# Kernel tuning notes

Measured on AMD Instinct MI355X. Metric: run time of the kernel, lower is better.

## Reference

```python
"""Hybrid bidirectional encoder trunk (2 layers), applied with the same weights to two request batches.

Inputs:  x_prompt (BATCH, SEQ, D_MODEL), x_sample (DEC_BATCH, DEC_SEQ, D_MODEL), plus weights.
Outputs: (y_prompt (BATCH, SEQ, D_MODEL), y_sample (DEC_BATCH, DEC_SEQ, D_MODEL)).

Each layer: h += 1/2 SwiGLU(RMSNorm(h)); h += Mixer(RMSNorm(h)); h += 1/2 SwiGLU(RMSNorm(h)).
Even layers: Mixer = [A: dilated sliding-window attention (mixture of dilations, ALiBi) ||
                      B: GQA with per-head RMS-normed q/k and 2-D axial rotary positions],
             one combined input projection, outputs concatenated into one output projection.
Odd layers:  Mixer = C: windowed (+-128) GQA with a learned per-head sink logit and ALiBi.
Final RMSNorm.
"""
import jax, jax.numpy as jnp
from jax import lax
import numpy as np

D_MODEL = 1024
BATCH = 1
SEQ = 16384
DEPTH = 2
DEC_BATCH = 4
DEC_SEQ = 4096

HEAD_DIM = 64
GRID_W = 64
BLOCK = 128
D_FF = 2816
EPS = 1e-6
NEG = -1e30
A_HEADS = 8
A_BRANCHES = ((128, 1), (512, 4), (2048, 16))
B_Q_HEADS = 8
B_KV_HEADS = 2
ROPE_THETA = 10000.0
C_Q_HEADS = 16
C_KV_HEADS = 4
C_WINDOW = 128

N_EVEN = (DEPTH + 1) // 2
N_ODD = DEPTH // 2
A_W = A_HEADS * HEAD_DIM
BQ_W = B_Q_HEADS * HEAD_DIM
BKV_W = B_KV_HEADS * HEAD_DIM
AB_COLS = 3 * A_W + BQ_W + 2 * BKV_W
AB_OUT = A_W + BQ_W
CQ_W = C_Q_HEADS * HEAD_DIM
CKV_W = C_KV_HEADS * HEAD_DIM
C_COLS = CQ_W + 2 * CKV_W


def alibi_slopes(n):
    return jnp.asarray(2.0 ** (-8.0 * (np.arange(n) + 1) / n), dtype=jnp.float32)


def rmsnorm(x, g):
    xf = x.astype(jnp.float32)
    y = xf * lax.rsqrt(jnp.mean(xf * xf, axis=-1, keepdims=True) + EPS)
    return (y * g.astype(jnp.float32)).astype(x.dtype)


def swiglu(x, w1, w3, w2):
    return (jax.nn.silu(x @ w1) * (x @ w3)) @ w2


def dilated_attention(q, k, v, slopes):
    """q,k,v: (B,T,H,Dh). Each branch gathers keys at offsets d*j, |d*j| <= window/2.
    Branch outputs are combined weighted by their softmax denominators."""
    bsz, T, H, Dh = q.shape
    nb = T // BLOCK
    scale = Dh ** -0.5
    offsets = [np.arange(-(w // (2 * d)), w // (2 * d) + 1) * d for (w, d) in A_BRANCHES]
    qb = q.reshape(bsz, nb, BLOCK, H, Dh).swapaxes(0, 1)
    starts = jnp.arange(nb) * BLOCK

    def one_block(args):
        qblk, start = args
        qf = qblk.astype(jnp.float32) * scale
        qpos = start + jnp.arange(BLOCK)
        ms, ls, os_ = [], [], []
        for off in offsets:
            off_j = jnp.asarray(off, dtype=jnp.int32)
            idx = qpos[:, None] + off_j[None, :]
            valid = (idx >= 0) & (idx < T)
            idxc = jnp.clip(idx, 0, T - 1)
            kg = jnp.take(k, idxc, axis=1).astype(jnp.float32)
            vg = jnp.take(v, idxc, axis=1).astype(jnp.float32)
            s = jnp.einsum('bqhd,bqkhd->bhqk', qf, kg)
            s = s - slopes[:, None, None] * jnp.abs(off_j.astype(jnp.float32))[None, None, :]
            s = jnp.where(valid[None, None], s, NEG)
            m = jnp.max(s, axis=-1, keepdims=True)
            p = jnp.exp(s - m)
            l = jnp.sum(p, axis=-1, keepdims=True)
            o = jnp.einsum('bhqk,bqkhd->bhqd', p, vg) / l
            ms.append(m); ls.append(l); os_.append(o)
        m_all = jnp.stack(ms)
        wgt = jnp.exp(m_all - jnp.max(m_all, axis=0, keepdims=True)) * jnp.stack(ls)
        out = jnp.sum(wgt * jnp.stack(os_), axis=0) / jnp.sum(wgt, axis=0)
        return out.transpose(0, 2, 1, 3)

    out = lax.map(one_block, (qb, starts))
    return out.swapaxes(0, 1).reshape(bsz, T, H, Dh)


def axial_rope(T):
    rows = T // GRID_W
    row = jnp.repeat(jnp.arange(rows), GRID_W).astype(jnp.float32)
    col = jnp.tile(jnp.arange(GRID_W), rows).astype(jnp.float32)
    half = HEAD_DIM // 2
    freqs = ROPE_THETA ** (-jnp.arange(0, half, 2, dtype=jnp.float32) / half)
    ang = jnp.concatenate([row[:, None] * freqs, col[:, None] * freqs], axis=-1)
    return jnp.cos(ang)[:, None, :], jnp.sin(ang)[:, None, :]


def apply_rope(x, cos, sin):
    xf = x.astype(jnp.float32)
    x1, x2 = xf[..., 0::2], xf[..., 1::2]
    r = jnp.stack([x1 * cos - x2 * sin, x1 * sin + x2 * cos], axis=-1)
    return r.reshape(xf.shape)


def global_gqa(q, k, v):
    """q: (B,T,Hq,Dh) f32, k,v: (B,T,Hkv,Dh). Dense bidirectional, 128-query blocks."""
    bsz, T, Hq, Dh = q.shape
    Hkv = k.shape[2]
    G = Hq // Hkv
    nb = T // BLOCK
    scale = Dh ** -0.5
    kf = k.astype(jnp.float32)
    vf = v.astype(jnp.float32)
    qb = (q * scale).reshape(bsz, nb, BLOCK, Hkv, G, Dh).swapaxes(0, 1)

    def one_block(qblk):
        s = jnp.einsum('bqhgd,bkhd->bhgqk', qblk, kf)
        p = jax.nn.softmax(s, axis=-1)
        return jnp.einsum('bhgqk,bkhd->bqhgd', p, vf)

    out = lax.map(one_block, qb)
    return out.swapaxes(0, 1).reshape(bsz, T, Hq, Dh)


def banded_sink_gqa(q, k, v, sinks, slopes):
    """q: (B,T,Hq,Dh), k,v: (B,T,Hkv,Dh); |t-s| <= C_WINDOW, ALiBi, per-head sink logit."""
    bsz, T, Hq, Dh = q.shape
    Hkv = k.shape[2]
    G = Hq // Hkv
    nb = T // BLOCK
    scale = Dh ** -0.5
    qb = q.astype(jnp.float32).reshape(bsz, nb, BLOCK, Hkv, G, Dh) * scale

    def band(x):
        xp = jnp.pad(x.astype(jnp.float32), ((0, 0), (BLOCK, BLOCK), (0, 0), (0, 0)))
        xp = xp.reshape(bsz, nb + 2, BLOCK, Hkv, Dh)
        return jnp.concatenate([xp[:, :-2], xp[:, 1:-1], xp[:, 2:]], axis=2)

    kw, vw = band(k), band(v)
    rel = (jnp.arange(3 * BLOCK) - BLOCK)[None, :] - jnp.arange(BLOCK)[:, None]
    kpos = (jnp.arange(nb) * BLOCK)[:, None] + jnp.arange(3 * BLOCK)[None, :] - BLOCK
    valid = (jnp.abs(rel)[None] <= C_WINDOW) & ((kpos >= 0) & (kpos < T))[:, None, :]
    s = jnp.einsum('bnqhgd,bnkhd->bnhgqk', qb, kw)
    s = s - slopes.reshape(Hkv, G)[:, :, None, None] * jnp.abs(rel).astype(jnp.float32)
    s = jnp.where(valid[None, :, None, None], s, NEG)
    sk = sinks.astype(jnp.float32).reshape(Hkv, G)[:, :, None, None]
    m = jnp.maximum(jnp.max(s, axis=-1, keepdims=True), sk)
    p = jnp.exp(s - m)
    denom = jnp.sum(p, axis=-1, keepdims=True) + jnp.exp(sk - m)
    o = jnp.einsum('bnhgqk,bnkhd->bnqhgd', p / denom, vw)
    return o.reshape(bsz, T, Hq, Dh)


def mixer_ab(u, w_in, w_out, q_gain, k_gain):
    bsz, T, _ = u.shape
    proj = u @ w_in
    splits = list(np.cumsum([A_W, A_W, A_W, BQ_W, BKV_W]))
    aq, ak, av, bq, bk, bv = jnp.split(proj, splits, axis=-1)
    shp = lambda t, h: t.reshape(bsz, T, h, HEAD_DIM)
    a_out = dilated_attention(shp(aq, A_HEADS), shp(ak, A_HEADS), shp(av, A_HEADS), alibi_slopes(A_HEADS))
    cos, sin = axial_rope(T)
    bqh = apply_rope(rmsnorm(shp(bq, B_Q_HEADS), q_gain), cos, sin)
    bkh = apply_rope(rmsnorm(shp(bk, B_KV_HEADS), k_gain), cos, sin)
    b_out = global_gqa(bqh, bkh, shp(bv, B_KV_HEADS))
    cat = jnp.concatenate([a_out.reshape(bsz, T, A_W), b_out.reshape(bsz, T, BQ_W)], axis=-1).astype(u.dtype)
    return cat @ w_out


def mixer_c(u, w_in, w_out, sinks):
    bsz, T, _ = u.shape
    proj = u @ w_in
    cq, ck, cv = jnp.split(proj, [CQ_W, CQ_W + CKV_W], axis=-1)
    o = banded_sink_gqa(cq.reshape(bsz, T, C_Q_HEADS, HEAD_DIM), ck.reshape(bsz, T, C_KV_HEADS, HEAD_DIM),
                        cv.reshape(bsz, T, C_KV_HEADS, HEAD_DIM), sinks, alibi_slopes(C_Q_HEADS))
    return o.reshape(bsz, T, CQ_W).astype(u.dtype) @ w_out


def trunk(x, norm_g, ffn_w1, ffn_w3, ffn_w2, ab_w_in, ab_w_out, ab_q_gain, ab_k_gain,
          c_w_in, c_w_out, c_sink, final_g):
    h = x
    for layer in range(DEPTH):
        h = h + 0.5 * swiglu(rmsnorm(h, norm_g[layer, 0]), ffn_w1[layer, 0], ffn_w3[layer, 0], ffn_w2[layer, 0])
        u = rmsnorm(h, norm_g[layer, 1])
        i = layer // 2
        if layer % 2 == 0:
            h = h + mixer_ab(u, ab_w_in[i], ab_w_out[i], ab_q_gain[i], ab_k_gain[i])
        else:
            h = h + mixer_c(u, c_w_in[i], c_w_out[i], c_sink[i])
        h = h + 0.5 * swiglu(rmsnorm(h, norm_g[layer, 2]), ffn_w1[layer, 1], ffn_w3[layer, 1], ffn_w2[layer, 1])
    return rmsnorm(h, final_g)


def setup_inputs(seed: int = 0) -> dict:
    key = jax.random.key(seed)
    ks = jax.random.split(key, 16)
    f32 = jnp.float32
    nrm = lambda k, shape, fan_in: jax.random.normal(k, shape, f32) * (fan_in ** -0.5)
    return {
        "x_prompt": jax.random.normal(ks[0], (BATCH, SEQ, D_MODEL), f32),
        "x_sample": jax.random.normal(ks[1], (DEC_BATCH, DEC_SEQ, D_MODEL), f32),
        "norm_g": 1.0 + 0.01 * jax.random.normal(ks[2], (DEPTH, 3, D_MODEL), f32),
        "ffn_w1": nrm(ks[3], (DEPTH, 2, D_MODEL, D_FF), D_MODEL),
        "ffn_w3": nrm(ks[4], (DEPTH, 2, D_MODEL, D_FF), D_MODEL),
        "ffn_w2": nrm(ks[5], (DEPTH, 2, D_FF, D_MODEL), D_FF),
        "ab_w_in": nrm(ks[6], (N_EVEN, D_MODEL, AB_COLS), D_MODEL),
        "ab_w_out": nrm(ks[7], (N_EVEN, AB_OUT, D_MODEL), AB_OUT),
        "ab_q_gain": 1.0 + 0.01 * jax.random.normal(ks[8], (N_EVEN, HEAD_DIM), f32),
        "ab_k_gain": 1.0 + 0.01 * jax.random.normal(ks[9], (N_EVEN, HEAD_DIM), f32),
        "c_w_in": nrm(ks[10], (N_ODD, D_MODEL, C_COLS), D_MODEL),
        "c_w_out": nrm(ks[11], (N_ODD, CQ_W, D_MODEL), CQ_W),
        "c_sink": jax.random.normal(ks[12], (N_ODD, C_Q_HEADS), f32),
        "final_g": 1.0 + 0.01 * jax.random.normal(ks[13], (D_MODEL,), f32),
    }


def reference(x_prompt, x_sample, norm_g, ffn_w1, ffn_w3, ffn_w2, ab_w_in, ab_w_out, ab_q_gain, ab_k_gain,
              c_w_in, c_w_out, c_sink, final_g):
    y_prompt = trunk(x_prompt, norm_g, ffn_w1, ffn_w3, ffn_w2, ab_w_in, ab_w_out, ab_q_gain, ab_k_gain,
                     c_w_in, c_w_out, c_sink, final_g)
    y_sample = trunk(x_sample, norm_g, ffn_w1, ffn_w3, ffn_w2, ab_w_in, ab_w_out, ab_q_gain, ab_k_gain,
                     c_w_in, c_w_out, c_sink, final_g)
    return (y_prompt, y_sample)
```

## Files before the change

### kernel.hip

```cpp
#include <hip/hip_runtime.h>
#include <hip/hip_cooperative_groups.h>
#include <cstdio>
namespace cg = cooperative_groups;

typedef unsigned short bf16_t;
typedef short bf16x8 __attribute__((ext_vector_type(8)));
typedef float f32x16 __attribute__((ext_vector_type(16)));
#define DI __device__ __forceinline__
#define OPAQUE_TID(v) int v = threadIdx.x; asm volatile("" : "+v"(v))
#define MFMA32(a, b, c) __builtin_amdgcn_mfma_f32_32x32x16_bf16((a), (b), (c), 0, 0, 0)

constexpr int NTOK = 32768, DM = 1024, DFF = 2816;
constexpr int PROMPT_T = 16384, SAMPLE_T = 4096;
constexpr float EPS = 1e-6f;
constexpr float LOG2E = 1.4426950408889634f;

constexpr size_t W_UPA = 0, W_DNA = 5767168, W_UPB = 8650752, W_DNB = 14417920, W_IN = 17301504, W_OUT = 19660800, W_TOTAL = 20709376;

struct Params {
  const float* x_prompt; const float* x_sample; const float* norm_g; const float* w1; const float* w3; const float* w2;
  const float* ab_w_in; const float* ab_w_out; const float* ab_qg; const float* ab_kg;
  const float* c_w_in; const float* c_w_out; const float* c_sink; const float* final_g;
  float* h; bf16_t* wts; bf16_t* xn; bf16_t* big; unsigned* bar;
  int ffn_chunks; int pad;
};

DI bf16_t f2bf(float x) { unsigned u = __float_as_uint(x); u += 0x7fffu + ((u >> 16) & 1u); return (bf16_t)(u >> 16); }
DI float bf2f(bf16_t v) { return __uint_as_float(((unsigned)v) << 16); }
DI float bflo(unsigned u) { return __uint_as_float(u << 16); }
DI float bfhi(unsigned u) { return __uint_as_float(u & 0xffff0000u); }
typedef __bf16 bf16x2_t __attribute__((ext_vector_type(2)));
typedef float f32x2_t __attribute__((ext_vector_type(2)));
DI unsigned pack2(float lo, float hi) { f32x2_t v = {lo, hi}; return __builtin_bit_cast(unsigned, __builtin_convertvector(v, bf16x2_t)); }
DI int crow(int reg, int h) { return (reg & 3) + 8 * (reg >> 2) + 4 * h; }

DI void convert_tile(const float* __restrict__ src, int K, int N, int kt, int nt, bf16_t* __restrict__ dst, int mode, float* lds) {
  OPAQUE_TID(tid);
#pragma unroll 4
  for (int i = 0; i < 8; ++i) { int e = tid + 512 * i; int kk = e >> 6, nn = e & 63; lds[kk * 65 + nn] = src[(size_t)(kt * 64 + kk) * N + nt * 64 + nn]; }
  __syncthreads();
  { const int nn = tid >> 3, kc = tid & 7, n = nt * 64 + nn;
    const int drow = (mode == 0) ? n : ((n >> 7) * 256 + (n & 127) + (mode == 2 ? 128 : 0));
    const float* lp = lds + kc * 8 * 65 + nn;
    uint4 v; v.x = pack2(lp[0], lp[65]); v.y = pack2(lp[130], lp[195]); v.z = pack2(lp[260], lp[325]); v.w = pack2(lp[390], lp[455]);
    *(uint4*)(dst + (size_t)drow * K + kt * 64 + kc * 8) = v; }
  __syncthreads();
}

DI void convert_phase(const Params& p, int layer, float* lds) {
  const int n_in = (layer == 0) ? 2304 : 1536;
  const int t_up = 16 * 44, t_dn = 44 * 16, t_in = 16 * (n_in / 64), t_out = 16 * 16;
  const int total = 4 * t_up + 2 * t_dn + t_in + t_out;
  for (int u = blockIdx.x; u < total; u += gridDim.x) {
    int r = u; const float* src; bf16_t* dst; int K, N, mode;
    if (r < 6 * t_up) {
      int mtx = r / t_up; r -= mtx * t_up; int f = mtx / 3, which = mtx % 3;
      size_t base = (size_t)(layer * 2 + f) * DM * DFF;
      if (which == 0) { src = p.w1 + base; K = DM; N = DFF; mode = 1; dst = p.wts + (f ? W_UPB : W_UPA); }
      else if (which == 1) { src = p.w3 + base; K = DM; N = DFF; mode = 2; dst = p.wts + (f ? W_UPB : W_UPA); }
      else { src = p.w2 + base; K = DFF; N = DM; mode = 0; dst = p.wts + (f ? W_DNB : W_DNA); }
    } else if (r < 6 * t_up + t_in) {
      r -= 6 * t_up; src = (layer == 0) ? p.ab_w_in : p.c_w_in; K = DM; N = n_in; mode = 0; dst = p.wts + W_IN;
    } else {
      r -= 6 * t_up + t_in; src = (layer == 0) ? p.ab_w_out : p.c_w_out; K = DM; N = DM; mode = 0; dst = p.wts + W_OUT;
    }
    const int ntn = N / 64; const int kt = r / ntn, nt = r % ntn;
    convert_tile(src, K, N, kt, nt, dst, mode, lds);
  }
}

DI void norm_phase(const Params& p, int mode, const float* __restrict__ g) {
  OPAQUE_TID(tid);
  const int lane = tid & 63, wave = tid >> 6;
  float4 gv[4];
#pragma unroll
  for (int i = 0; i < 4; ++i) gv[i] = *(const float4*)(g + lane * 4 + 256 * i);
  for (int row = blockIdx.x * 8 + wave; row < NTOK; row += gridDim.x * 8) {
    const float* src = (mode == 0) ? ((row < PROMPT_T) ? p.x_prompt + (size_t)row * DM : p.x_sample + (size_t)(row - PROMPT_T) * DM) : p.h + (size_t)row * DM;
    float4 v[4]; float ss = 0.f;
#pragma unroll
    for (int i = 0; i < 4; ++i) { v[i] = *(const float4*)(src + lane * 4 + 256 * i); ss += v[i].x * v[i].x + v[i].y * v[i].y + v[i].z * v[i].z + v[i].w * v[i].w; }
#pragma unroll
    for (int o = 32; o > 0; o >>= 1) ss += __shfl_xor(ss, o);
    const float r = rsqrtf(ss * (1.0f / DM) + EPS);
#pragma unroll
    for (int i = 0; i < 4; ++i) {
      float4 y; y.x = v[i].x * r * gv[i].x; y.y = v[i].y * r * gv[i].y; y.z = v[i].z * r * gv[i].z; y.w = v[i].w * r * gv[i].w;
      if (mode == 0) *(float4*)(p.h + (size_t)row * DM + lane * 4 + 256 * i) = v[i];
      if (mode == 2) *(float4*)(p.h + (size_t)row * DM + lane * 4 + 256 * i) = y;
      else { uint2 o2; o2.x = pack2(y.x, y.y); o2.y = pack2(y.z, y.w); *(uint2*)(p.xn + (size_t)row * DM + lane * 4 + 256 * i) = o2; }
    }
  }
}

typedef float f32x4 __attribute__((ext_vector_type(4)));
typedef unsigned u32x4 __attribute__((ext_vector_type(4)));
#define PG8_LAS __attribute__((address_space(3)))
constexpr int BM = 256, BK = 64, HALF = 128, HTB = HALF * BK * 2, STAGE_B = 4 * HTB, NXCD = 8, WGM = 8;
DI int lds_byte(int r, int c) { const int st = (r >> 4) * 2 + (c >> 5), rr = r & 15, cc = c & 31, ob = rr * 64 + cc * 2; return st * 1024 + (ob ^ (((ob >> 9) & 1) << 5)); }
DI void stage_rc(int b, int& R, int& C) { const int st = b / 1024, sb = b % 1024, swz = sb ^ (((sb >> 9) & 1) << 5); R = (st >> 1) * 16 + swz / 64; C = (st & 1) * 32 + (swz % 64) / 2; }
DI int perm32(int rho) { const int n = rho >> 4, i = rho & 15; return 8 * (i >> 2) + 4 * n + (i & 3); }
struct Unit { int pm, pn; };
struct StaticOrder {
  int nM, nN, nwg, G, c;
  DI void init(int M, int N, int G_, int c_) { nM = M / BM; nN = N / BM; nwg = nM * nN; G = G_; c = c_; }
  DI bool next(int i, Unit& u) const {
    const long L = (long)i * G + c; if (L >= nwg) return false;
    int wgid = (int)L; { const int q = nwg / NXCD, r = nwg % NXCD, xcd = wgid % NXCD, off = wgid / NXCD; wgid = (xcd < r ? xcd * (q + 1) : r * (q + 1) + (xcd - r) * q) + off; }
    const int nig = WGM * nN, gid = wgid / nig, fm = gid * WGM, gsz = (nM - fm) < WGM ? (nM - fm) : WGM;
    u.pm = fm + ((wgid % nig) % gsz); u.pn = (wgid % nig) / gsz; return true;
  }
};
struct EpiProj {
  static constexpr bool PERM = true;
  bf16_t* O; int ldc;
  DI void init(f32x4 (&acc)[2][2][4][2], const Unit&, int, int, int, int) const {
#pragma unroll
    for (int a = 0; a < 2; ++a)
#pragma unroll
      for (int b = 0; b < 2; ++b)
#pragma unroll
        for (int m = 0; m < 4; ++m)
#pragma unroll
          for (int n = 0; n < 2; ++n) acc[a][b][m][n] = (f32x4){0.f, 0.f, 0.f, 0.f};
  }
  DI void operator()(const f32x4 (&acc)[2][2][4][2], const Unit& u, int wr, int wc, int fr, int fq) const {
    const int row0 = u.pm * BM + wr * 64 + fr, col0 = u.pn * BM + wc * 32 + 8 * fq;
#pragma unroll
    for (int ai = 0; ai < 2; ++ai)
#pragma unroll
      for (int m = 0; m < 4; ++m) { bf16_t* rowp = O + (size_t)(row0 + ai * HALF + m * 16) * ldc + col0;
#pragma unroll
        for (int bj = 0; bj < 2; ++bj) { const f32x4 v0 = acc[ai][bj][m][0], v1 = acc[ai][bj][m][1];
          u32x4 w; w.x = pack2(v0[0], v0[1]); w.y = pack2(v0[2], v0[3]); w.z = pack2(v1[0], v1[1]); w.w = pack2(v1[2], v1[3]);
          *(u32x4*)(rowp + bj * HALF) = w; } }
  }
};
struct EpiUp {
  static constexpr bool PERM = true;
  bf16_t* O;
  DI void init(f32x4 (&acc)[2][2][4][2], const Unit&, int, int, int, int) const {
#pragma unroll
    for (int a = 0; a < 2; ++a)
#pragma unroll
      for (int b = 0; b < 2; ++b)
#pragma unroll
        for (int m = 0; m < 4; ++m)
#pragma unroll
          for (int n = 0; n < 2; ++n) acc[a][b][m][n] = (f32x4){0.f, 0.f, 0.f, 0.f};
  }
  DI void operator()(const f32x4 (&acc)[2][2][4][2], const Unit& u, int wr, int wc, int fr, int fq) const {
    const int row0 = u.pm * BM + wr * 64 + fr, col0 = u.pn * HALF + wc * 32 + 8 * fq;
#pragma unroll
    for (int ai = 0; ai < 2; ++ai)
#pragma unroll
      for (int m = 0; m < 4; ++m) {
        float a[8];
#pragma unroll
        for (int n = 0; n < 2; ++n)
#pragma unroll
          for (int j = 0; j < 4; ++j) { const float u1 = acc[ai][0][m][n][j], u3 = acc[ai][1][m][n][j]; a[4 * n + j] = u1 * u3 * __builtin_amdgcn_rcpf(1.f + __builtin_amdgcn_exp2f(-LOG2E * u1)); }
        u32x4 w; w.x = pack2(a[0], a[1]); w.y = pack2(a[2], a[3]); w.z = pack2(a[4], a[5]); w.w = pack2(a[6], a[7]);
        *(u32x4*)(O + (size_t)(row0 + ai * HALF + m * 16) * DFF + col0) = w; }
  }
};
struct EpiResid {
  static constexpr bool PERM = false;
  float* C; float coef;
  DI void init(f32x4 (&acc)[2][2][4][2], const Unit& u, int wr, int wc, int fr, int fq) const {
    const int row0 = u.pm * BM + wr * 64 + fr, col0 = u.pn * BM + wc * 32 + 4 * fq; const float ic = 1.f / coef;
#pragma unroll
    for (int ai = 0; ai < 2; ++ai)
#pragma unroll
      for (int m = 0; m < 4; ++m) { const float* rowp = C + (size_t)(row0 + ai * HALF + m * 16) * DM + col0;
#pragma unroll
        for (int bj = 0; bj < 2; ++bj)
#pragma unroll
          for (int n = 0; n < 2; ++n) acc[ai][bj][m][n] = *(const f32x4*)(rowp + bj * HALF + n * 16) * ic; }
  }
  DI void operator()(const f32x4 (&acc)[2][2][4][2], const Unit& u, int wr, int wc, int fr, int fq) const {
    const int row0 = u.pm * BM + wr * 64 + fr, col0 = u.pn * BM + wc * 32 + 4 * fq;
#pragma unroll
    for (int ai = 0; ai < 2; ++ai)
#pragma unroll
      for (int m = 0; m < 4; ++m) { float* rowp = C + (size_t)(row0 + ai * HALF + m * 16) * DM + col0;
#pragma unroll
        for (int bj = 0; bj < 2; ++bj)
#pragma unroll
          for (int n = 0; n < 2; ++n) *(f32x4*)(rowp + bj * HALF + n * 16) = acc[ai][bj][m][n] * coef; }
  }
};

template <class Epi>
DI void gemm_phase(const bf16_t* __restrict__ gA, const bf16_t* __restrict__ gBt, int M, int N, int K, const Epi& E, char* lds_generic) {
  PG8_LAS unsigned char* lds = (PG8_LAS unsigned char*)lds_generic;
  OPAQUE_TID(tid);
  const int wid = __builtin_amdgcn_readfirstlane(tid >> 6), lane = tid & 63, wr = wid >> 2, wc = wid & 3, fr = lane & 15, fq = lane >> 4;
  const int nt = K / BK;
  StaticOrder S; S.init(M, N, gridDim.x, blockIdx.x);
  unsigned voffA[2], voffB[2];
#pragma unroll
  for (int i = 0; i < 2; ++i) { int R, C; stage_rc(tid * 16 + i * 8192, R, C); const int Rb = Epi::PERM ? ((R & ~31) + perm32(R & 31)) : R;
    voffA[i] = (unsigned)(R * K + C) * 2u; voffB[i] = (unsigned)(Rb * K + C) * 2u; }
  const size_t kstep = (size_t)(BK * 2);
  const size_t hstep = (size_t)HALF * K * 2;
  const size_t tstep = 2 * hstep;
  const unsigned ldsw = (unsigned)wid * 1024u;
  const int aoff = lds_byte(wr * 64 + fr, fq * 8), boff = lds_byte(wc * 32 + fr, fq * 8);
#define PG8_SA(b, h) (((b) * 2 + (h)) * HTB)
#define PG8_SB(b, h) ((4 + (b) * 2 + (h)) * HTB)
#define PG8_STAGE(bufoff, gbase, voff) do { _Pragma("unroll") for (int _i = 0; _i < 2; ++_i) \
    __builtin_amdgcn_global_load_lds((const unsigned*)((const char*)(gbase) + (voff)[_i]), (PG8_LAS unsigned*)(lds + (bufoff) + ldsw + _i * 8192), 16, 0, 0); } while (0)
#define PG8_LDA(dst, b, h) do { _Pragma("unroll") for (int m = 0; m < 4; ++m) _Pragma("unroll") for (int k = 0; k < 2; ++k) dst[m][k] = *(const PG8_LAS bf16x8*)(lds + PG8_SA(b, h) + aoff + m * 2048 + k * 1024); } while (0)
#define PG8_LDB(dst, b, h) do { _Pragma("unroll") for (int n = 0; n < 2; ++n) _Pragma("unroll") for (int k = 0; k < 2; ++k) dst[n][k] = *(const PG8_LAS bf16x8*)(lds + PG8_SB(b, h) + boff + n * 2048 + k * 1024); } while (0)
#define PG8_MMA(ai, bj, At, Bt) do { __builtin_amdgcn_s_setprio(1); _Pragma("unroll") for (int m = 0; m < 4; ++m) _Pragma("unroll") for (int n = 0; n < 2; ++n) _Pragma("unroll") for (int k = 0; k < 2; ++k) \
    acc[ai][bj][m][n] = __builtin_amdgcn_mfma_f32_16x16x32_bf16(Bt[n][k], At[m][k], acc[ai][bj][m][n], 0, 0, 0); __builtin_amdgcn_s_setprio(0); } while (0)
#define PG8_WAIT_V(n) asm volatile("s_waitcnt vmcnt(" #n ")" ::: "memory")
#define PG8_WAIT_L(n) asm volatile("s_waitcnt lgkmcnt(" #n ")" ::: "memory")
#define PG8_BAR __builtin_amdgcn_s_barrier()
#define PG8_SCHED __builtin_amdgcn_sched_barrier(0)
  Unit cur, nxt; int ui = 0;
  if (!S.next(0, cur)) return;
  f32x4 acc[2][2][4][2];
  E.init(acc, cur, wr, wc, fr, fq);
  bf16x8 At[4][2], B0[2][2], B1[2][2];
  const char* cA = (const char*)gA + (size_t)cur.pm * tstep; const char* cB = (const char*)gBt + (size_t)cur.pn * tstep;
  PG8_STAGE(PG8_SB(0, 0), cB, voffB); PG8_STAGE(PG8_SA(0, 0), cA, voffA); PG8_STAGE(PG8_SB(0, 1), cB + hstep, voffB); PG8_STAGE(PG8_SA(0, 1), cA + hstep, voffA);
  if (wr == 1) PG8_BAR;
  PG8_WAIT_V(4); PG8_BAR;
  PG8_STAGE(PG8_SB(1, 0), cB + kstep, voffB); PG8_STAGE(PG8_SA(1, 0), cA + kstep, voffA); PG8_STAGE(PG8_SB(1, 1), cB + hstep + kstep, voffB);
  PG8_WAIT_V(6); PG8_BAR;
  for (;;) {
    const bool has_next = S.next(ui + 1, nxt);
    const char* nA = has_next ? (const char*)gA + (size_t)nxt.pm * tstep : cA; const char* nB = has_next ? (const char*)gBt + (size_t)nxt.pn * tstep : cB;
    for (int t = 0; t < nt; t += 2) {
      const bool last = (t == nt - 2);
      const char* a1 = cA + (size_t)(t + 1) * kstep;
      const char* a2 = last ? nA : cA + (size_t)(t + 2) * kstep; const char* b2 = last ? nB : cB + (size_t)(t + 2) * kstep;
      const char* a3 = a2 + kstep; const char* b3 = b2 + kstep;
      PG8_LDB(B0, 0, 0); PG8_SCHED; PG8_LDA(At, 0, 0); PG8_STAGE(PG8_SA(1, 1), a1 + hstep, voffA);
      PG8_WAIT_L(8); PG8_BAR; PG8_WAIT_L(0); PG8_MMA(0, 0, At, B0); PG8_BAR; PG8_SCHED;
      PG8_LDB(B1, 0, 1); PG8_STAGE(PG8_SB(0, 0), b2, voffB);
      PG8_BAR; PG8_WAIT_L(0); PG8_MMA(0, 1, At, B1); PG8_BAR;
      PG8_LDA(At, 0, 1); PG8_STAGE(PG8_SA(0, 0), a2, voffA);
      PG8_BAR; PG8_WAIT_L(0); PG8_MMA(1, 0, At, B0); PG8_BAR; PG8_SCHED;
      PG8_STAGE(PG8_SB(0, 1), b2 + hstep, voffB);
      PG8_WAIT_V(6); PG8_BAR; PG8_MMA(1, 1, At, B1); PG8_BAR;
      PG8_LDB(B0, 1, 0); PG8_SCHED; PG8_LDA(At, 1, 0); PG8_STAGE(PG8_SA(0, 1), a2 + hstep, voffA);
      PG8_WAIT_L(8); PG8_BAR; PG8_WAIT_L(0); PG8_MMA(0, 0, At, B0); PG8_BAR; PG8_SCHED;
      PG8_LDB(B1, 1, 1); PG8_STAGE(PG8_SB(1, 0), b3, voffB);
      PG8_BAR; PG8_WAIT_L(0); PG8_MMA(0, 1, At, B1); PG8_BAR;
      PG8_LDA(At, 1, 1); PG8_STAGE(PG8_SA(1, 0), a3, voffA);
      PG8_BAR; PG8_WAIT_L(0); PG8_MMA(1, 0, At, B0); PG8_BAR; PG8_SCHED;
      PG8_STAGE(PG8_SB(1, 1), b3 + hstep, voffB);
      PG8_WAIT_V(6); PG8_BAR; PG8_MMA(1, 1, At, B1); PG8_BAR;
    }
    E(acc, cur, wr, wc, fr, fq);
    if (!has_next) break;
    E.init(acc, nxt, wr, wc, fr, fq);
    cur = nxt; cA = nA; cB = nB; ++ui;
  }
  PG8_WAIT_V(0);
  if (wr == 0) PG8_BAR;
  PG8_BAR;
#undef PG8_SA
#undef PG8_SB
#undef PG8_STAGE
#undef PG8_LDA
#undef PG8_LDB
#undef PG8_MMA
#undef PG8_WAIT_V
#undef PG8_WAIT_L
#undef PG8_BAR
#undef PG8_SCHED
}

DI void bprep_phase(const Params& p) {
  OPAQUE_TID(tid);
  const int pi = tid & 31, tl = tid >> 5;
  const float fr = exp2f(-(float)((pi & 15) * 2) * (1.0f / 32.0f) * 13.287712379549449f);
  const float qg0 = p.ab_qg[2 * pi], qg1 = p.ab_qg[2 * pi + 1], kg0 = p.ab_kg[2 * pi], kg1 = p.ab_kg[2 * pi + 1];
  for (int t = blockIdx.x * 16 + tl; t < NTOK; t += gridDim.x * 16) {
    const int pos = (t < PROMPT_T) ? t : ((t - PROMPT_T) & (SAMPLE_T - 1));
    const float ang = (float)((pi < 16) ? (pos >> 6) : (pos & 63)) * fr;
    const float cs = __cosf(ang), sn = __sinf(ang);
    unsigned* rowp = (unsigned*)(p.big + (size_t)t * 2304);
#pragma unroll
    for (int hd = 0; hd < 10; ++hd) {
      const int col = (hd < 8) ? (1536 + hd * 64) : (2048 + (hd - 8) * 64);
      unsigned u = rowp[(col >> 1) + pi];
      float x1 = bflo(u), x2 = bfhi(u);
      float ss = x1 * x1 + x2 * x2;
#pragma unroll
      for (int o = 16; o > 0; o >>= 1) ss += __shfl_xor(ss, o);
      const float r = rsqrtf(ss * (1.0f / 64.0f) + EPS);
      x1 = x1 * r * ((hd < 8) ? qg0 : kg0); x2 = x2 * r * ((hd < 8) ? qg1 : kg1);
      rowp[(col >> 1) + pi] = pack2(x1 * cs - x2 * sn, x1 * sn + x2 * cs);
// ... 108 lines not shown
      for (int r = 0; r < 16; ++r) { s[nq][0][r] = 0.f; s[nq][1][r] = 0.f; }
#pragma unroll
    for (int ks = 0; ks < 4; ++ks) {
      const bf16x8 k0 = *(const bf16x8*)(kb_ + ks * 2048), k1 = *(const bf16x8*)(kb_ + ks * 2048 + 512);
#pragma unroll
      for (int nq = 0; nq < NQ; ++nq) { s[nq][0] = MFMA32(k0, qf[nq][ks], s[nq][0]); s[nq][1] = MFMA32(k1, qf[nq][ks], s[nq][1]); }
    }
  };
  auto SM = [&](int kt) {
#pragma unroll
    for (int nq = 0; nq < NQ; ++nq) {
      f32x16& s0 = s[nq][0]; f32x16& s1 = s[nq][1];
      float mx = -1e30f;
      if (MODE == 1) {
      } else if (MODE == 0) {
        const float* tb = (const float*)(lds + TAB_OFF) + (kt * 64 + 4 * hh - (q0w + 32 * nq + r32) + TAB_ZERO);
#pragma unroll
        for (int r = 0; r < 16; ++r) {
          const float va = fmaf(s0[r], C2, tb[(r & 3) + 8 * (r >> 2)]), vb = fmaf(s1[r], C2, tb[(r & 3) + 8 * (r >> 2) + 32]);
          s0[r] = va; s1[r] = vb; mx = fmaxf(mx, fmaxf(va, vb));
        }
      } else {
        const float* tb = (const float*)(lds + TAB_OFF) + (wave & 3) * 384 + (kt * 64 + 4 * hh - (q0w + 32 * nq + r32) + 192);
#pragma unroll
        for (int r = 0; r < 16; ++r) {
          const float va = fmaf(s0[r], C2, tb[(r & 3) + 8 * (r >> 2)]), vb = fmaf(s1[r], C2, tb[(r & 3) + 8 * (r >> 2) + 32]);
          s0[r] = va; s1[r] = vb; mx = fmaxf(mx, fmaxf(va, vb));
        }
      }
      float mn;
      if (MODE == 1) {
        mn = sink2;
      } else {
        mx = fmaxf(mx, __shfl_xor(mx, 32));
        mn = fmaxf(m2[nq], mx);
        if (__any(mn > m2[nq])) {
          const float alpha = __builtin_amdgcn_exp2f(m2[nq] - mn);
          l[nq] *= alpha;
#pragma unroll
          for (int r = 0; r < 16; ++r) { o[nq][0][r] *= alpha; o[nq][1][r] *= alpha; }
        }
        m2[nq] = mn;
      }
      float ls = 0.f;
#pragma unroll
      for (int r = 0; r < 16; ++r) {
        float pa, pb;
        if (MODE == 1) { pa = __builtin_amdgcn_exp2f(fmaf(s0[r], C2, -mn)); pb = __builtin_amdgcn_exp2f(fmaf(s1[r], C2, -mn)); }
        else { pa = __builtin_amdgcn_exp2f(s0[r] - mn); pb = __builtin_amdgcn_exp2f(s1[r] - mn); }
        s0[r] = pa; s1[r] = pb; ls += pa + pb;
      }
      l[nq] += ls;
#pragma unroll
      for (int ks = 0; ks < 4; ++ks) {
        uint4 t4;
        const int rb = 8 * (ks & 1);
        if (ks < 2) { t4.x = pack2(s0[rb], s0[rb + 1]); t4.y = pack2(s0[rb + 2], s0[rb + 3]); t4.z = pack2(s0[rb + 4], s0[rb + 5]); t4.w = pack2(s0[rb + 6], s0[rb + 7]); }
        else { t4.x = pack2(s1[rb], s1[rb + 1]); t4.y = pack2(s1[rb + 2], s1[rb + 3]); t4.z = pack2(s1[rb + 4], s1[rb + 5]); t4.w = pack2(s1[rb + 6], s1[rb + 7]); }
        pf[nq][ks] = __builtin_bit_cast(bf16x8, t4);
      }
    }
  };
  auto PV = [&](int slot) {
    const char* vb_ = lds + slot * 16384 + vfo;
#pragma unroll
    for (int ks = 0; ks < 4; ++ks) {
      const s16x4 a0 = vtr(vb_ + ks * 1024), a1 = vtr(vb_ + ks * 1024 + 512);
      const s16x4 b0 = vtr(vb_ + 4096 + ks * 1024), b1 = vtr(vb_ + 4096 + ks * 1024 + 512);
      const bf16x8 v0 = __builtin_shufflevector(a0, a1, 0, 1, 2, 3, 4, 5, 6, 7);
      const bf16x8 v1 = __builtin_shufflevector(b0, b1, 0, 1, 2, 3, 4, 5, 6, 7);
#pragma unroll
      for (int nq = 0; nq < NQ; ++nq) { o[nq][0] = MFMA32(v0, pf[nq][ks], o[nq][0]); o[nq][1] = MFMA32(v1, pf[nq][ks], o[nq][1]); }
    }
  };
  int slot = 0, sp = 0;
// ... 99 lines not shown
  nloc = mine > 0u ? mine : 1u; nx = cnt > 0u ? cnt : 1u;
}
DI void xcd_barrier(const XcdBarrier& b) {
  asm volatile("s_waitcnt vmcnt(0)" ::: "memory");
  __syncthreads();
  if (threadIdx.x == 0) {
    unsigned* bar = b.bar;
    __builtin_amdgcn_s_waitcnt(0);
    unsigned nloc = b.st[0], nx = b.st[1];
    if (nloc == 0u) { xcd_barrier_complete(bar, b.x, nloc, nx); b.st[0] = nloc; b.st[1] = nx; }
    const unsigned old = xb_add(&bar[XB_XSUB(b.x)], 1u);
    const unsigned gen = old / nloc;
    if (old + 1u == (gen + 1u) * nloc) {
      __builtin_amdgcn_fence(__ATOMIC_RELEASE, "agent");
      asm volatile("s_waitcnt vmcnt(0)" ::: "memory");
      const unsigned og = xb_add(&bar[XB_TOP], 1u);
      const unsigned tg = og / nx;
      if (og + 1u == (tg + 1u) * nx) xb_add(&bar[XB_TOPGEN], 1u);
      else XB_SPIN(xb_ld(&bar[XB_TOPGEN]) == tg, bar);
      __builtin_amdgcn_fence(__ATOMIC_ACQUIRE, "agent");
      xb_add(&bar[XB_XGEN(b.x)], 1u);
      asm volatile("s_waitcnt vmcnt(0)" ::: "memory");
    } else {
      XB_SPIN(xb_ld(&bar[XB_XGEN(b.x)]) == gen, bar);
      __builtin_amdgcn_fence(__ATOMIC_ACQUIRE, "agent");
      asm volatile("s_waitcnt vmcnt(0)" ::: "memory");
    }
  }
  __syncthreads();
}

__global__ void __launch_bounds__(512) fwd_megakernel(Params p) {
  cg::grid_group grid = cg::this_grid();
  __shared__ __attribute__((aligned(1024))) char lds[2 * STAGE_B + 16];
  volatile unsigned* bst = (volatile unsigned*)(lds + 2 * STAGE_B);
  if (threadIdx.x < 2) bst[threadIdx.x] = 0u;
  __syncthreads();
  XcdBarrier xb; xb.bar = p.bar; xb.x = xb_xcc_id(); xb.st = bst;
  if (threadIdx.x == 0) (void)xb_add(&p.bar[XB_XCNT(xb.x)], 1u);
  convert_phase(p, 0, (float*)lds);
  norm_phase(p, 0, p.norm_g);
  grid.sync();
  for (int layer = 0; layer < 2; ++layer) {
    for (int f = 0; f < 2; ++f) {
      if (f == 1) {
        if (layer == 0) gemm_phase(p.xn, p.wts + W_IN, NTOK, 2304, DM, EpiProj{p.big, 2304}, lds);
        else gemm_phase(p.xn, p.wts + W_IN, NTOK, 1536, DM, EpiProj{p.big, 1536}, lds);
        xcd_barrier(xb);
        if (layer == 0) {
          bprep_phase(p);
          xcd_barrier(xb);
          attn_phase_l0(p, lds);
        } else {
          attn_phase_l1(p, lds);
        }
        xcd_barrier(xb);
        gemm_phase(p.xn, p.wts + W_OUT, NTOK, DM, DM, EpiResid{p.h, 1.0f}, lds);
        xcd_barrier(xb);
        norm_phase(p, 1, p.norm_g + (layer * 3 + 2) * DM);
        xcd_barrier(xb);
      }
      const int rows = NTOK / p.ffn_chunks;
      for (int c = 0; c < p.ffn_chunks; ++c) {
        gemm_phase(p.xn + (size_t)c * rows * DM, p.wts + (f ? W_UPB : W_UPA), rows, 2 * DFF, DM, EpiUp{p.big}, lds);
        xcd_barrier(xb);
        gemm_phase(p.big, p.wts + (f ? W_DNB : W_DNA), rows, DM, DFF, EpiResid{p.h + (size_t)c * rows * DM, 0.5f}, lds);
        xcd_barrier(xb);
      }
      if (f == 0) { norm_phase(p, 1, p.norm_g + (layer * 3 + 1) * DM); xcd_barrier(xb); }
    }
    if (layer == 0) { convert_phase(p, 1, (float*)lds); norm_phase(p, 1, p.norm_g + 3 * DM); xcd_barrier(xb); }
  }
  norm_phase(p, 2, p.final_g);
}

extern "C" void kernel_launch(void* const* d_in, const int* in_sizes, int n_in, void* d_out, int out_size, void* d_ws, size_t ws_size, hipStream_t stream) {
  static int grid_blocks = 0;
  if (!grid_blocks) {
    int dev = 0, cus = 0, per_cu = 0;
    hipGetDevice(&dev);
    hipDeviceGetAttribute(&cus, hipDeviceAttributeMultiprocessorCount, dev);
    hipOccupancyMaxActiveBlocksPerMultiprocessor(&per_cu, fwd_megakernel, 512, 0);
    if (per_cu > 1) per_cu = 1;
    if (per_cu < 1) per_cu = 1;
    grid_blocks = cus * per_cu;
  }
  Params p{};
  p.x_prompt = (const float*)d_in[0]; p.x_sample = (const float*)d_in[1]; p.norm_g = (const float*)d_in[2];
  p.w1 = (const float*)d_in[3]; p.w3 = (const float*)d_in[4]; p.w2 = (const float*)d_in[5];
  p.ab_w_in = (const float*)d_in[6]; p.ab_w_out = (const float*)d_in[7]; p.ab_qg = (const float*)d_in[8]; p.ab_kg = (const float*)d_in[9];
  p.c_w_in = (const float*)d_in[10]; p.c_w_out = (const float*)d_in[11]; p.c_sink = (const float*)d_in[12]; p.final_g = (const float*)d_in[13];
  p.h = (float*)d_out;
  char* ws = (char*)d_ws;
  const size_t MiB = 1024 * 1024;
  p.wts = (bf16_t*)ws;
  p.xn = (bf16_t*)(ws + 40 * MiB);
  p.big = (bf16_t*)(ws + 104 * MiB);
  p.bar = (unsigned*)(ws + 280 * MiB);
  p.ffn_chunks = (ws_size >= 280 * MiB + 65536) ? 1 : 2;
  if (p.ffn_chunks == 2) p.bar = (unsigned*)(ws + 250 * MiB);
  hipMemsetAsync(p.bar, 0, XCD_BAR_WORDS * sizeof(unsigned), stream);
  p.pad = 0;
  void* args[] = {&p};
  hipError_t e = hipLaunchCooperativeKernel((void*)fwd_megakernel, dim3(grid_blocks), dim3(512), args, 0, stream);
  if (e != hipSuccess) fprintf(stderr, "cooperative launch failed: %s (grid %d)\n", hipGetErrorString(e), grid_blocks);
}
```

Baseline: 4.183 ms.

## Fold RMSNorm into GEMM epilogues via per-row sum-of-squares and gain-prescaled weights

New measurement: 3.890 ms. 7.0% less time.

```diff
diff --git a/kernel.hip b/kernel.hip
--- a/kernel.hip
+++ b/kernel.hip
@@ -21,7 +21,7 @@
   const float* x_prompt; const float* x_sample; const float* norm_g; const float* w1; const float* w3; const float* w2;
   const float* ab_w_in; const float* ab_w_out; const float* ab_qg; const float* ab_kg;
   const float* c_w_in; const float* c_w_out; const float* c_sink; const float* final_g;
-  float* h; bf16_t* wts; bf16_t* xn; bf16_t* big; unsigned* bar;
+  float* h; bf16_t* wts; bf16_t* xn; bf16_t* big; unsigned* bar; float* ssq; bf16_t* h16;
   int ffn_chunks; int pad;
 };
 
@@ -34,10 +34,10 @@
 DI unsigned pack2(float lo, float hi) { f32x2_t v = {lo, hi}; return __builtin_bit_cast(unsigned, __builtin_convertvector(v, bf16x2_t)); }
 DI int crow(int reg, int h) { return (reg & 3) + 8 * (reg >> 2) + 4 * h; }
 
-DI void convert_tile(const float* __restrict__ src, int K, int N, int kt, int nt, bf16_t* __restrict__ dst, int mode, float* lds) {
+DI void convert_tile(const float* __restrict__ src, int K, int N, int kt, int nt, bf16_t* __restrict__ dst, int mode, const float* __restrict__ g, float* lds) {
   OPAQUE_TID(tid);
 #pragma unroll 4
-  for (int i = 0; i < 8; ++i) { int e = tid + 512 * i; int kk = e >> 6, nn = e & 63; lds[kk * 65 + nn] = src[(size_t)(kt * 64 + kk) * N + nt * 64 + nn]; }
+  for (int i = 0; i < 8; ++i) { int e = tid + 512 * i; int kk = e >> 6, nn = e & 63; lds[kk * 65 + nn] = src[(size_t)(kt * 64 + kk) * N + nt * 64 + nn] * (g ? g[kt * 64 + kk] : 1.f); }
   __syncthreads();
   { const int nn = tid >> 3, kc = tid & 7, n = nt * 64 + nn;
     const int drow = (mode == 0) ? n : ((n >> 7) * 256 + (n & 127) + (mode == 2 ? 128 : 0));
@@ -52,44 +52,54 @@
   const int t_up = 16 * 44, t_dn = 44 * 16, t_in = 16 * (n_in / 64), t_out = 16 * 16;
   const int total = 4 * t_up + 2 * t_dn + t_in + t_out;
   for (int u = blockIdx.x; u < total; u += gridDim.x) {
-    int r = u; const float* src; bf16_t* dst; int K, N, mode;
+    int r = u; const float* src; bf16_t* dst; int K, N, mode; const float* g = nullptr;
     if (r < 6 * t_up) {
       int mtx = r / t_up; r -= mtx * t_up; int f = mtx / 3, which = mtx % 3;
       size_t base = (size_t)(layer * 2 + f) * DM * DFF;
-      if (which == 0) { src = p.w1 + base; K = DM; N = DFF; mode = 1; dst = p.wts + (f ? W_UPB : W_UPA); }
-      else if (which == 1) { src = p.w3 + base; K = DM; N = DFF; mode = 2; dst = p.wts + (f ? W_UPB : W_UPA); }
+      if (which == 0) { src = p.w1 + base; K = DM; N = DFF; mode = 1; dst = p.wts + (f ? W_UPB : W_UPA); g = p.norm_g + (layer * 3 + (f ? 2 : 0)) * DM; }
+      else if (which == 1) { src = p.w3 + base; K = DM; N = DFF; mode = 2; dst = p.wts + (f ? W_UPB : W_UPA); g = p.norm_g + (layer * 3 + (f ? 2 : 0)) * DM; }
       else { src = p.w2 + base; K = DFF; N = DM; mode = 0; dst = p.wts + (f ? W_DNB : W_DNA); }
     } else if (r < 6 * t_up + t_in) {
-      r -= 6 * t_up; src = (layer == 0) ? p.ab_w_in : p.c_w_in; K = DM; N = n_in; mode = 0; dst = p.wts + W_IN;
+      r -= 6 * t_up; src = (layer == 0) ? p.ab_w_in : p.c_w_in; K = DM; N = n_in; mode = 0; dst = p.wts + W_IN; g = p.norm_g + (layer * 3 + 1) * DM;
     } else {
       r -= 6 * t_up + t_in; src = (layer == 0) ? p.ab_w_out : p.c_w_out; K = DM; N = DM; mode = 0; dst = p.wts + W_OUT;
     }
     const int ntn = N / 64; const int kt = r / ntn, nt = r % ntn;
-    convert_tile(src, K, N, kt, nt, dst, mode, lds);
-  }
-}
-
-DI void norm_phase(const Params& p, int mode, const float* __restrict__ g) {
+    convert_tile(src, K, N, kt, nt, dst, mode, g, lds);
+  }
+}
+
+DI void init_phase(const Params& p) {
+  OPAQUE_TID(tid);
+  const int lane = tid & 63, wave = tid >> 6;
+  for (int row = blockIdx.x * 8 + wave; row < NTOK; row += gridDim.x * 8) {
+    const float* src = (row < PROMPT_T) ? p.x_prompt + (size_t)row * DM : p.x_sample + (size_t)(row - PROMPT_T) * DM;
+    float ss = 0.f;
+#pragma unroll
+    for (int i = 0; i < 4; ++i) { const float4 v = *(const float4*)(src + lane * 4 + 256 * i); ss += v.x * v.x + v.y * v.y + v.z * v.z + v.w * v.w;
+      uint2 o2; o2.x = pack2(v.x, v.y); o2.y = pack2(v.z, v.w); *(uint2*)(p.h16 + (size_t)row * DM + lane * 4 + 256 * i) = o2; }
+#pragma unroll
+    for (int o = 32; o > 0; o >>= 1) ss += __shfl_xor(ss, o);
+    if (lane < 16) p.ssq[(size_t)row * 16 + lane] = (lane == 0) ? ss : 0.f;
+  }
+}
+DI void final_norm_phase(const Params& p) {
   OPAQUE_TID(tid);
   const int lane = tid & 63, wave = tid >> 6;
   float4 gv[4];
 #pragma unroll
-  for (int i = 0; i < 4; ++i) gv[i] = *(const float4*)(g + lane * 4 + 256 * i);
+  for (int i = 0; i < 4; ++i) gv[i] = *(const float4*)(p.final_g + lane * 4 + 256 * i);
   for (int row = blockIdx.x * 8 + wave; row < NTOK; row += gridDim.x * 8) {
-    const float* src = (mode == 0) ? ((row < PROMPT_T) ? p.x_prompt + (size_t)row * DM : p.x_sample + (size_t)(row - PROMPT_T) * DM) : p.h + (size_t)row * DM;
     float4 v[4]; float ss = 0.f;
 #pragma unroll
-    for (int i = 0; i < 4; ++i) { v[i] = *(const float4*)(src + lane * 4 + 256 * i); ss += v[i].x * v[i].x + v[i].y * v[i].y + v[i].z * v[i].z + v[i].w * v[i].w; }
+    for (int i = 0; i < 4; ++i) { const uint2 u = *(const uint2*)(p.xn + (size_t)row * DM + lane * 4 + 256 * i);
+      v[i].x = bflo(u.x); v[i].y = bfhi(u.x); v[i].z = bflo(u.y); v[i].w = bfhi(u.y); ss += v[i].x * v[i].x + v[i].y * v[i].y + v[i].z * v[i].z + v[i].w * v[i].w; }
 #pragma unroll
     for (int o = 32; o > 0; o >>= 1) ss += __shfl_xor(ss, o);
     const float r = rsqrtf(ss * (1.0f / DM) + EPS);
 #pragma unroll
-    for (int i = 0; i < 4; ++i) {
-      float4 y; y.x = v[i].x * r * gv[i].x; y.y = v[i].y * r * gv[i].y; y.z = v[i].z * r * gv[i].z; y.w = v[i].w * r * gv[i].w;
-      if (mode == 0) *(float4*)(p.h + (size_t)row * DM + lane * 4 + 256 * i) = v[i];
-      if (mode == 2) *(float4*)(p.h + (size_t)row * DM + lane * 4 + 256 * i) = y;
-      else { uint2 o2; o2.x = pack2(y.x, y.y); o2.y = pack2(y.z, y.w); *(uint2*)(p.xn + (size_t)row * DM + lane * 4 + 256 * i) = o2; }
-    }
+    for (int i = 0; i < 4; ++i) { float4 y; y.x = v[i].x * r * gv[i].x; y.y = v[i].y * r * gv[i].y; y.z = v[i].z * r * gv[i].z; y.w = v[i].w * r * gv[i].w;
+      *(float4*)(p.h + (size_t)row * DM + lane * 4 + 256 * i) = y; }
   }
 }
 
@@ -111,83 +121,79 @@
     u.pm = fm + ((wgid % nig) % gsz); u.pn = (wgid % nig) / gsz; return true;
   }
 };
+constexpr int RT_OFF = 8 * HTB + 64;
+DI void acc_zero(f32x4 (&acc)[2][2][4][2]) {
+#pragma unroll
+  for (int a = 0; a < 2; ++a)
+#pragma unroll
+    for (int b = 0; b < 2; ++b)
+#pragma unroll
+      for (int m = 0; m < 4; ++m)
+#pragma unroll
+        for (int n = 0; n < 2; ++n) acc[a][b][m][n] = (f32x4){0.f, 0.f, 0.f, 0.f};
+}
 struct EpiProj {
-  static constexpr bool PERM = true;
-  bf16_t* O; int ldc;
-  DI void init(f32x4 (&acc)[2][2][4][2], const Unit&, int, int, int, int) const {
-#pragma unroll
-    for (int a = 0; a < 2; ++a)
-#pragma unroll
-      for (int b = 0; b < 2; ++b)
-#pragma unroll
-        for (int m = 0; m < 4; ++m)
-#pragma unroll
-          for (int n = 0; n < 2; ++n) acc[a][b][m][n] = (f32x4){0.f, 0.f, 0.f, 0.f};
-  }
-  DI void operator()(const f32x4 (&acc)[2][2][4][2], const Unit& u, int wr, int wc, int fr, int fq) const {
+  static constexpr bool PERM = true, NEEDS_R = true;
+  bf16_t* O; int ldc; const float* ssq;
+  DI void init(f32x4 (&acc)[2][2][4][2], const Unit&, int, int, int, int) const { acc_zero(acc); }
+  DI void operator()(const f32x4 (&acc)[2][2][4][2], const Unit& u, int wr, int wc, int fr, int fq, const PG8_LAS float* rt) const {
     const int row0 = u.pm * BM + wr * 64 + fr, col0 = u.pn * BM + wc * 32 + 8 * fq;
 #pragma unroll
     for (int ai = 0; ai < 2; ++ai)
 #pragma unroll
-      for (int m = 0; m < 4; ++m) { bf16_t* rowp = O + (size_t)(row0 + ai * HALF + m * 16) * ldc + col0;
-#pragma unroll
-        for (int bj = 0; bj < 2; ++bj) { const f32x4 v0 = acc[ai][bj][m][0], v1 = acc[ai][bj][m][1];
+      for (int m = 0; m < 4; ++m) { bf16_t* rowp = O + (size_t)(row0 + ai * HALF + m * 16) * ldc + col0; const float r = rt[ai * HALF + wr * 64 + m * 16 + fr];
+#pragma unroll
+        for (int bj = 0; bj < 2; ++bj) { const f32x4 v0 = acc[ai][bj][m][0] * r, v1 = acc[ai][bj][m][1] * r;
           u32x4 w; w.x = pack2(v0[0], v0[1]); w.y = pack2(v0[2], v0[3]); w.z = pack2(v1[0], v1[1]); w.w = pack2(v1[2], v1[3]);
           *(u32x4*)(rowp + bj * HALF) = w; } }
   }
 };
 struct EpiUp {
-  static constexpr bool PERM = true;
-  bf16_t* O;
-  DI void init(f32x4 (&acc)[2][2][4][2], const Unit&, int, int, int, int) const {
-#pragma unroll
-    for (int a = 0; a < 2; ++a)
-#pragma unroll
-      for (int b = 0; b < 2; ++b)
-#pragma unroll
-        for (int m = 0; m < 4; ++m)
-#pragma unroll
-          for (int n = 0; n < 2; ++n) acc[a][b][m][n] = (f32x4){0.f, 0.f, 0.f, 0.f};
-  }
-  DI void operator()(const f32x4 (&acc)[2][2][4][2], const Unit& u, int wr, int wc, int fr, int fq) const {
+  static constexpr bool PERM = true, NEEDS_R = true;
+  bf16_t* O; const float* ssq;
+  DI void init(f32x4 (&acc)[2][2][4][2], const Unit&, int, int, int, int) const { acc_zero(acc); }
+  DI void operator()(const f32x4 (&acc)[2][2][4][2], const Unit& u, int wr, int wc, int fr, int fq, const PG8_LAS float* rt) const {
     const int row0 = u.pm * BM + wr * 64 + fr, col0 = u.pn * HALF + wc * 32 + 8 * fq;
 #pragma unroll
     for (int ai = 0; ai < 2; ++ai)
 #pragma unroll
       for (int m = 0; m < 4; ++m) {
+        const float r = rt[ai * HALF + wr * 64 + m * 16 + fr];
         float a[8];
 #pragma unroll
         for (int n = 0; n < 2; ++n)
 #pragma unroll
-          for (int j = 0; j < 4; ++j) { const float u1 = acc[ai][0][m][n][j], u3 = acc[ai][1][m][n][j]; a[4 * n + j] = u1 * u3 * __builtin_amdgcn_rcpf(1.f + __builtin_amdgcn_exp2f(-LOG2E * u1)); }
+          for (int j = 0; j < 4; ++j) { const float u1 = acc[ai][0][m][n][j] * r, u3 = acc[ai][1][m][n][j] * r; a[4 * n + j] = u1 * u3 * __builtin_amdgcn_rcpf(1.f + __builtin_amdgcn_exp2f(-LOG2E * u1)); }
         u32x4 w; w.x = pack2(a[0], a[1]); w.y = pack2(a[2], a[3]); w.z = pack2(a[4], a[5]); w.w = pack2(a[6], a[7]);
         *(u32x4*)(O + (size_t)(row0 + ai * HALF + m * 16) * DFF + col0) = w; }
   }
 };
 struct EpiResid {
-  static constexpr bool PERM = false;
-  float* C; float coef;
+  static constexpr bool PERM = true, NEEDS_R = false;
+  const bf16_t* src; bf16_t* dst; float coef; float* ssq;
   DI void init(f32x4 (&acc)[2][2][4][2], const Unit& u, int wr, int wc, int fr, int fq) const {
-    const int row0 = u.pm * BM + wr * 64 + fr, col0 = u.pn * BM + wc * 32 + 4 * fq; const float ic = 1.f / coef;
+    const int row0 = u.pm * BM + wr * 64 + fr, col0 = u.pn * BM + wc * 32 + 8 * fq; const float ic = 1.f / coef;
 #pragma unroll
     for (int ai = 0; ai < 2; ++ai)
 #pragma unroll
-      for (int m = 0; m < 4; ++m) { const float* rowp = C + (size_t)(row0 + ai * HALF + m * 16) * DM + col0;
-#pragma unroll
-        for (int bj = 0; bj < 2; ++bj)
-#pragma unroll
-          for (int n = 0; n < 2; ++n) acc[ai][bj][m][n] = *(const f32x4*)(rowp + bj * HALF + n * 16) * ic; }
-  }
-  DI void operator()(const f32x4 (&acc)[2][2][4][2], const Unit& u, int wr, int wc, int fr, int fq) const {
-    const int row0 = u.pm * BM + wr * 64 + fr, col0 = u.pn * BM + wc * 32 + 4 * fq;
+      for (int m = 0; m < 4; ++m) { const bf16_t* rowp = src + (size_t)(row0 + ai * HALF + m * 16) * DM + col0;
+#pragma unroll
+        for (int bj = 0; bj < 2; ++bj) { const u32x4 w = *(const u32x4*)(rowp + bj * HALF);
+          acc[ai][bj][m][0] = (f32x4){bflo(w.x), bfhi(w.x), bflo(w.y), bfhi(w.y)} * ic; acc[ai][bj][m][1] = (f32x4){bflo(w.z), bfhi(w.z), bflo(w.w), bfhi(w.w)} * ic; } }
+  }
+  DI void operator()(const f32x4 (&acc)[2][2][4][2], const Unit& u, int wr, int wc, int fr, int fq, const PG8_LAS float*) const {
+    const int row0 = u.pm * BM + wr * 64 + fr, col0 = u.pn * BM + wc * 32 + 8 * fq;
 #pragma unroll
     for (int ai = 0; ai < 2; ++ai)
 #pragma unroll
-      for (int m = 0; m < 4; ++m) { float* rowp = C + (size_t)(row0 + ai * HALF + m * 16) * DM + col0;
-#pragma unroll
-        for (int bj = 0; bj < 2; ++bj)
-#pragma unroll
-          for (int n = 0; n < 2; ++n) *(f32x4*)(rowp + bj * HALF + n * 16) = acc[ai][bj][m][n] * coef; }
+      for (int m = 0; m < 4; ++m) { const int row = row0 + ai * HALF + m * 16; bf16_t* rowp = dst + (size_t)row * DM + col0; float ss = 0.f;
+#pragma unroll
+        for (int bj = 0; bj < 2; ++bj) { const f32x4 v0 = acc[ai][bj][m][0] * coef, v1 = acc[ai][bj][m][1] * coef;
+          ss += v0[0] * v0[0] + v0[1] * v0[1] + v0[2] * v0[2] + v0[3] * v0[3] + v1[0] * v1[0] + v1[1] * v1[1] + v1[2] * v1[2] + v1[3] * v1[3];
+          u32x4 w; w.x = pack2(v0[0], v0[1]); w.y = pack2(v0[2], v0[3]); w.z = pack2(v1[0], v1[1]); w.w = pack2(v1[2], v1[3]);
+          *(u32x4*)(rowp + bj * HALF) = w; }
+        ss += __shfl_xor(ss, 16); ss += __shfl_xor(ss, 32);
+        if (fq == 0) ssq[(size_t)row * 16 + u.pn * 4 + wc] = ss; }
   }
 };
 
@@ -223,6 +229,11 @@
   if (!S.next(0, cur)) return;
   f32x4 acc[2][2][4][2];
   E.init(acc, cur, wr, wc, fr, fq);
+#define PG8_RTAB(unit, buf) do { if constexpr (Epi::NEEDS_R) { const int rr_ = tid >> 1, hf_ = tid & 1; \
+    const float4* sp_ = (const float4*)(E.ssq + (size_t)((unit).pm * BM + rr_) * 16 + hf_ * 8); const float4 a_ = sp_[0], b_ = sp_[1]; \
+    float ss_ = a_.x + a_.y + a_.z + a_.w + b_.x + b_.y + b_.z + b_.w; ss_ += __shfl_xor(ss_, 1); \
+    if (!hf_) ((PG8_LAS float*)(lds + RT_OFF))[(buf) * 256 + rr_] = rsqrtf(ss_ * (1.0f / DM) + EPS); } } while (0)
+  PG8_RTAB(cur, 0);
   bf16x8 At[4][2], B0[2][2], B1[2][2];
   const char* cA = (const char*)gA + (size_t)cur.pm * tstep; const char* cB = (const char*)gBt + (size_t)cur.pn * tstep;
   PG8_STAGE(PG8_SB(0, 0), cB, voffB); PG8_STAGE(PG8_SA(0, 0), cA, voffA); PG8_STAGE(PG8_SB(0, 1), cB + hstep, voffB); PG8_STAGE(PG8_SA(0, 1), cA + hstep, voffA);
@@ -255,14 +266,16 @@
       PG8_STAGE(PG8_SB(1, 1), b3 + hstep, voffB);
       PG8_WAIT_V(6); PG8_BAR; PG8_MMA(1, 1, At, B1); PG8_BAR;
     }
-    E(acc, cur, wr, wc, fr, fq);
+    E(acc, cur, wr, wc, fr, fq, (const PG8_LAS float*)(lds + RT_OFF) + (ui & 1) * 256);
     if (!has_next) break;
     E.init(acc, nxt, wr, wc, fr, fq);
+    PG8_RTAB(nxt, (ui + 1) & 1);
     cur = nxt; cA = nA; cB = nB; ++ui;
   }
   PG8_WAIT_V(0);
   if (wr == 0) PG8_BAR;
   PG8_BAR;
+#undef PG8_RTAB
 #undef PG8_SA
 #undef PG8_SB
 #undef PG8_STAGE
@@ -437,15 +450,16 @@
       if (MODE == 1) {
         mn = sink2;
       } else {
-        mx = fmaxf(mx, __shfl_xor(mx, 32));
-        mn = fmaxf(m2[nq], mx);
-        if (__any(mn > m2[nq])) {
+        if (__any(mx > m2[nq] + 8.f)) {
+          mx = fmaxf(mx, __shfl_xor(mx, 32));
+          mn = fmaxf(m2[nq], mx);
           const float alpha = __builtin_amdgcn_exp2f(m2[nq] - mn);
           l[nq] *= alpha;
 #pragma unroll
           for (int r = 0; r < 16; ++r) { o[nq][0][r] *= alpha; o[nq][1][r] *= alpha; }
+          m2[nq] = mn;
         }
-        m2[nq] = mn;
+        mn = m2[nq];
       }
       float ls = 0.f;
 #pragma unroll
@@ -611,20 +625,20 @@
 
 __global__ void __launch_bounds__(512) fwd_megakernel(Params p) {
   cg::grid_group grid = cg::this_grid();
-  __shared__ __attribute__((aligned(1024))) char lds[2 * STAGE_B + 16];
-  volatile unsigned* bst = (volatile unsigned*)(lds + 2 * STAGE_B);
+  __shared__ __attribute__((aligned(1024))) char lds[8 * HTB + 64 + 2048];
+  volatile unsigned* bst = (volatile unsigned*)(lds + 8 * HTB);
   if (threadIdx.x < 2) bst[threadIdx.x] = 0u;
   __syncthreads();
   XcdBarrier xb; xb.bar = p.bar; xb.x = xb_xcc_id(); xb.st = bst;
   if (threadIdx.x == 0) (void)xb_add(&p.bar[XB_XCNT(xb.x)], 1u);
   convert_phase(p, 0, (float*)lds);
-  norm_phase(p, 0, p.norm_g);
+  init_phase(p);
   grid.sync();
   for (int layer = 0; layer < 2; ++layer) {
     for (int f = 0; f < 2; ++f) {
       if (f == 1) {
-        if (layer == 0) gemm_phase(p.xn, p.wts + W_IN, NTOK, 2304, DM, EpiProj{p.big, 2304}, lds);
-        else gemm_phase(p.xn, p.wts + W_IN, NTOK, 1536, DM, EpiProj{p.big, 1536}, lds);
+        if (layer == 0) gemm_phase(p.h16, p.wts + W_IN, NTOK, 2304, DM, EpiProj{p.big, 2304, p.ssq}, lds);
+        else gemm_phase(p.h16, p.wts + W_IN, NTOK, 1536, DM, EpiProj{p.big, 1536, p.ssq}, lds);
         xcd_barrier(xb);
         if (layer == 0) {
           bprep_phase(p);
@@ -634,23 +648,22 @@
           attn_phase_l1(p, lds);
         }
         xcd_barrier(xb);
-        gemm_phase(p.xn, p.wts + W_OUT, NTOK, DM, DM, EpiResid{p.h, 1.0f}, lds);
-        xcd_barrier(xb);
-        norm_phase(p, 1, p.norm_g + (layer * 3 + 2) * DM);
+        gemm_phase(p.xn, p.wts + W_OUT, NTOK, DM, DM, EpiResid{p.h16, p.h16, 1.0f, p.ssq}, lds);
         xcd_barrier(xb);
       }
       const int rows = NTOK / p.ffn_chunks;
+      const bool last = (layer == 1 && f == 1);
       for (int c = 0; c < p.ffn_chunks; ++c) {
-        gemm_phase(p.xn + (size_t)c * rows * DM, p.wts + (f ? W_UPB : W_UPA), rows, 2 * DFF, DM, EpiUp{p.big}, lds);
+        const size_t ro = (size_t)c * rows;
+        gemm_phase(p.h16 + ro * DM, p.wts + (f ? W_UPB : W_UPA), rows, 2 * DFF, DM, EpiUp{p.big, p.ssq + ro * 16}, lds);
         xcd_barrier(xb);
-        gemm_phase(p.big, p.wts + (f ? W_DNB : W_DNA), rows, DM, DFF, EpiResid{p.h + (size_t)c * rows * DM, 0.5f}, lds);
+        gemm_phase(p.big, p.wts + (f ? W_DNB : W_DNA), rows, DM, DFF, EpiResid{p.h16 + ro * DM, (last ? p.xn : p.h16) + ro * DM, 0.5f, p.ssq + ro * 16}, lds);
         xcd_barrier(xb);
       }
-      if (f == 0) { norm_phase(p, 1, p.norm_g + (layer * 3 + 1) * DM); xcd_barrier(xb); }
-    }
-    if (layer == 0) { convert_phase(p, 1, (float*)lds); norm_phase(p, 1, p.norm_g + 3 * DM); xcd_barrier(xb); }
-  }
-  norm_phase(p, 2, p.final_g);
+    }
+    if (layer == 0) { convert_phase(p, 1, (float*)lds); xcd_barrier(xb); }
+  }
+  final_norm_phase(p);
 }
 
 extern "C" void kernel_launch(void* const* d_in, const int* in_sizes, int n_in, void* d_out, int out_size, void* d_ws, size_t ws_size, hipStream_t stream) {
@@ -675,9 +688,9 @@
   p.wts = (bf16_t*)ws;
   p.xn = (bf16_t*)(ws + 40 * MiB);
   p.big = (bf16_t*)(ws + 104 * MiB);
-  p.bar = (unsigned*)(ws + 280 * MiB);
-  p.ffn_chunks = (ws_size >= 280 * MiB + 65536) ? 1 : 2;
-  if (p.ffn_chunks == 2) p.bar = (unsigned*)(ws + 250 * MiB);
+  p.ffn_chunks = (ws_size >= 283 * MiB) ? 1 : 2;
+  { const size_t tail = (p.ffn_chunks == 1 ? 280 : 250) * MiB; p.bar = (unsigned*)(ws + tail); p.ssq = (float*)(ws + tail + 65536); }
+  p.h16 = (bf16_t*)d_out;
   hipMemsetAsync(p.bar, 0, XCD_BAR_WORDS * sizeof(unsigned), stream);
   p.pad = 0;
   void* args[] = {&p};
```
